# Performance work log

Hardware: AMD Instinct MI355X
Metric: run time of the kernel (lower is better)

Reference implementation:

```python
"""One inference step (1 layer) of a hybrid decoder with parallel head groups (Hymba-style).

The layer reads one RMS-normalised input and applies a single combined input projection. Its columns are
partitioned between two mixers:
  A: RetNet multi-scale retention (8 heads, chunkwise-recurrent form, per-head RMS norm, swish gate)
  B: sliding-window (128) grouped-query softmax attention (8 q heads, 2 kv heads) with learned per-head
     sinks, QK-norm and ALiBi, computed in banded 128-query blocks.
The two mixer outputs are concatenated and passed through one output projection, followed by a residual
connection. Then pre-RMSNorm, a squared-ReLU MLP (4*D_MODEL) and another residual.

Inputs:
  x_prompt     (BATCH, SEQ, D_MODEL)              prompt tokens at positions 0..SEQ-1
  x_sample     (DEC_BATCH, DEC_SEQ, D_MODEL)      decode tokens at positions PAST_LEN..PAST_LEN+DEC_SEQ-1
  state_ret    (DEC_BATCH, N_RET_HEADS, HEAD_DIM, HEAD_DIM)  retention state after PAST_LEN tokens
  cache_swa_k  (DEC_BATCH, min(WINDOW,PAST_LEN), N_SWA_KV, HEAD_DIM)  last window keys (post QK-norm)
  cache_swa_v  (DEC_BATCH, min(WINDOW,PAST_LEN), N_SWA_KV, HEAD_DIM)  last window values
  weights: norm_mix_gain (D), w_in (D, IN_WIDTH), q_norm_gain (HEAD_DIM), k_norm_gain (HEAD_DIM),
           attn_sinks (N_SWA_HEADS), w_out (MIX_WIDTH, D), norm_ffn_gain (D), w_up (D, D_FF), w_down (D_FF, D)

Returns the tuple:
  (y_prompt (BATCH,SEQ,D), y_sample (DEC_BATCH,DEC_SEQ,D),
   state_ret_prompt (BATCH,H_R,HD,HD), cache_swa_k_prompt (BATCH,WINDOW,KV,HD), cache_swa_v_prompt (BATCH,WINDOW,KV,HD),
   state_ret_sample (DEC_BATCH,H_R,HD,HD), cache_swa_k_sample (DEC_BATCH,Wb,KV,HD), cache_swa_v_sample (DEC_BATCH,Wb,KV,HD))
"""
import jax, jax.numpy as jnp
from jax import lax
import numpy as np

D_MODEL = 1024
BATCH = 8
SEQ = 2048
DEPTH = 1
DEC_BATCH = 128
DEC_SEQ = 8
PAST_LEN = 16384

HEAD_DIM = 64
N_RET_HEADS = 8
RET_WIDTH = N_RET_HEADS * HEAD_DIM
N_SWA_HEADS = 8
N_SWA_KV = 2
SWA_GROUP = N_SWA_HEADS // N_SWA_KV
SWA_WIDTH = N_SWA_HEADS * HEAD_DIM
SWA_KV_WIDTH = N_SWA_KV * HEAD_DIM
MIX_WIDTH = RET_WIDTH + SWA_WIDTH
IN_WIDTH = 4 * RET_WIDTH + SWA_WIDTH + 2 * SWA_KV_WIDTH
D_FF = 4 * D_MODEL
WINDOW = 128
RET_CHUNK = 128
EPS = 1e-6
NEG_INF = -1e30


def rms_norm(x, gain=None):
    xf = x.astype(jnp.float32)
    y = xf * lax.rsqrt(jnp.mean(xf * xf, axis=-1, keepdims=True) + EPS)
    if gain is not None:
        y = y * gain.astype(jnp.float32)
    return y.astype(x.dtype)


def retention_log_decay():
    return jnp.log(1.0 - 2.0 ** (-5.0 - jnp.arange(N_RET_HEADS, dtype=jnp.float32)))


def alibi_slopes():
    return 2.0 ** (-8.0 * jnp.arange(1, N_SWA_HEADS + 1, dtype=jnp.float32) / N_SWA_HEADS)


def retention(q, k, v, s0, chunk):
    """Chunkwise-recurrent retention. q,k,v: (B,T,H,D); s0: (B,H,D,D). Exact per-token causal."""
    b, t, h, d = q.shape
    n = t // chunk
    dt = q.dtype
    log_g = retention_log_decay()
    idx = jnp.arange(chunk, dtype=jnp.float32)
    diff = idx[:, None] - idx[None, :]
    intra = jnp.where(diff >= 0, jnp.exp(log_g[:, None, None] * jnp.maximum(diff, 0.0)), 0.0).astype(dt)
    q_decay = jnp.exp(log_g[:, None] * (idx + 1.0)).astype(dt)
    k_decay = jnp.exp(log_g[:, None] * (chunk - 1.0 - idx)).astype(dt)
    s_decay = jnp.exp(log_g * chunk).astype(dt)
    k = k * (d ** -0.5)

    def to_chunks(a):
        return a.reshape(b, n, chunk, h, a.shape[-1]).transpose(1, 0, 3, 2, 4)

    qc, kc, vc = to_chunks(q), to_chunks(k), to_chunks(v)

    def step(s, inp):
        qi, ki, vi = inp
        scores = jnp.einsum('bhld,bhmd->bhlm', qi, ki) * intra
        o = (jnp.einsum('bhlm,bhme->bhle', scores, vi)
             + jnp.einsum('bhld,bhde->bhle', qi * q_decay[..., None], s))
        s = s * s_decay[:, None, None] + jnp.einsum('bhld,bhle->bhde', ki * k_decay[..., None], vi)
        return s, o

    s, o = lax.scan(step, s0.astype(dt), (qc, kc, vc))
    o = o.transpose(1, 0, 3, 2, 4).reshape(b, t, h, v.shape[-1])
    return o, s


def sink_softmax(scores, sinks):
    """scores (..., KV, G, Q, S) float32; sinks (H,). Softmax with an extra per-head sink logit, sink column dropped."""
    sink = sinks.astype(jnp.float32).reshape(N_SWA_KV, SWA_GROUP)[:, :, None, None]
    sink_col = jnp.broadcast_to(sink, scores.shape[:-1] + (1,))
    p = jax.nn.softmax(jnp.concatenate([scores, sink_col], axis=-1), axis=-1)
    return p[..., :-1]


def swa_prompt(q, k, v, sinks):
    """Banded sliding-window GQA. q (B,T,H,D); k,v (B,T,KV,D). Each 128-query block reads its own and the previous block."""
    b, t, h, d = q.shape
    w = WINDOW
    n = t // w
    qb = q.reshape(b, n, w, N_SWA_KV, SWA_GROUP, d)
    kb = k.reshape(b, n, w, N_SWA_KV, d)
    vb = v.reshape(b, n, w, N_SWA_KV, d)
    pad = jnp.zeros_like(kb[:, :1])
    kk = jnp.concatenate([jnp.concatenate([pad, kb[:, :-1]], axis=1), kb], axis=2)
    vv = jnp.concatenate([jnp.concatenate([pad.astype(vb.dtype), vb[:, :-1]], axis=1), vb], axis=2)
    i = jnp.arange(w)[:, None]
    j = jnp.arange(2 * w)[None, :]
    dist = w + i - j
    key_pos = jnp.arange(n)[:, None, None] * w - w + j[None]
    valid = (dist >= 0)[None] & (dist < w)[None] & (key_pos >= 0)
    slopes = alibi_slopes().reshape(N_SWA_KV, SWA_GROUP)[:, :, None, None]
    scores = jnp.einsum('bnqkgd,bnskd->bnkgqs', qb, kk).astype(jnp.float32) * (d ** -0.5)
    scores = scores - slopes * dist.astype(jnp.float32)
    scores = jnp.where(valid[None, :, None, None], scores, NEG_INF)
    probs = sink_softmax(scores, sinks).astype(v.dtype)
    out = jnp.einsum('bnkgqs,bnskd->bnqkgd', probs, vv)
    return out.reshape(b, t, h * d)


def swa_sample(q, k, v, kbuf, vbuf, sinks):
    """Decode sliding-window GQA over the window buffer plus the new tokens."""
    b, t, h, d = q.shape
    wb = kbuf.shape[1]
    kk = jnp.concatenate([kbuf.astype(k.dtype), k], axis=1)
    vv = jnp.concatenate([vbuf.astype(v.dtype), v], axis=1)
    i = jnp.arange(t)[:, None]
    j = jnp.arange(wb + t)[None, :]
    dist = wb + i - j
    valid = (dist >= 0) & (dist < WINDOW)
    slopes = alibi_slopes().reshape(N_SWA_KV, SWA_GROUP)[:, :, None, None]
    qg = q.reshape(b, t, N_SWA_KV, SWA_GROUP, d)
    scores = jnp.einsum('bqkgd,bskd->bkgqs', qg, kk).astype(jnp.float32) * (d ** -0.5)
    scores = scores - slopes * dist.astype(jnp.float32)
    scores = jnp.where(valid, scores, NEG_INF)
    probs = sink_softmax(scores, sinks).astype(v.dtype)
    out = jnp.einsum('bkgqs,bskd->bqkgd', probs, vv).reshape(b, t, h * d)
    return out, kk[:, -wb:], vv[:, -wb:]


def decoder_layer(x, ret_state, win_k, win_v, norm_mix_gain, w_in, q_norm_gain, k_norm_gain,
                  attn_sinks, w_out, norm_ffn_gain, w_up, w_down):
    b, t, _ = x.shape
    hn = rms_norm(x, norm_mix_gain)
    proj = hn @ w_in
    cuts = np.cumsum([RET_WIDTH] * 4 + [SWA_WIDTH, SWA_KV_WIDTH]).tolist()
    q_r, k_r, v_r, g_r, q_s, k_s, v_s = jnp.split(proj, cuts, axis=-1)

    q_r = q_r.reshape(b, t, N_RET_HEADS, HEAD_DIM)
    k_r = k_r.reshape(b, t, N_RET_HEADS, HEAD_DIM)
    v_r = v_r.reshape(b, t, N_RET_HEADS, HEAD_DIM)
    if ret_state is None:
        ret_state = jnp.zeros((b, N_RET_HEADS, HEAD_DIM, HEAD_DIM), x.dtype)
    chunk = RET_CHUNK if t % RET_CHUNK == 0 else t
    o_r, new_ret = retention(q_r, k_r, v_r, ret_state, chunk)
    o_r = rms_norm(o_r).reshape(b, t, RET_WIDTH) * jax.nn.silu(g_r)

    q_s = rms_norm(q_s.reshape(b, t, N_SWA_HEADS, HEAD_DIM), q_norm_gain)
    k_s = rms_norm(k_s.reshape(b, t, N_SWA_KV, HEAD_DIM), k_norm_gain)
    v_s = v_s.reshape(b, t, N_SWA_KV, HEAD_DIM)
    if win_k is None:
        o_s = swa_prompt(q_s, k_s, v_s, attn_sinks)
        new_k, new_v = k_s[:, -WINDOW:], v_s[:, -WINDOW:]
    else:
        o_s, new_k, new_v = swa_sample(q_s, k_s, v_s, win_k, win_v, attn_sinks)

    h = x + jnp.concatenate([o_r, o_s], axis=-1) @ w_out
    hf = rms_norm(h, norm_ffn_gain)
    h = h + jnp.square(jax.nn.relu(hf @ w_up)) @ w_down
    return h, new_ret, new_k, new_v


def setup_inputs(seed: int = 0) -> dict:
    key = jax.random.key(seed)
    ks = jax.random.split(key, 14)
    wb = min(WINDOW, PAST_LEN)
    f32 = jnp.float32
    return {
        "x_prompt": jax.random.normal(ks[0], (BATCH, SEQ, D_MODEL), f32),
        "x_sample": jax.random.normal(ks[1], (DEC_BATCH, DEC_SEQ, D_MODEL), f32),
        "state_ret": 0.5 * jax.random.normal(ks[2], (DEC_BATCH, N_RET_HEADS, HEAD_DIM, HEAD_DIM), f32),
        "cache_swa_k": jax.random.normal(ks[3], (DEC_BATCH, wb, N_SWA_KV, HEAD_DIM), f32),
        "cache_swa_v": jax.random.normal(ks[4], (DEC_BATCH, wb, N_SWA_KV, HEAD_DIM), f32),
        "norm_mix_gain": 1.0 + 0.02 * jax.random.normal(ks[5], (D_MODEL,), f32),
        "w_in": jax.random.normal(ks[6], (D_MODEL, IN_WIDTH), f32) * D_MODEL ** -0.5,
        "q_norm_gain": 1.0 + 0.02 * jax.random.normal(ks[7], (HEAD_DIM,), f32),
        "k_norm_gain": 1.0 + 0.02 * jax.random.normal(ks[8], (HEAD_DIM,), f32),
        "attn_sinks": jax.random.normal(ks[9], (N_SWA_HEADS,), f32),
        "w_out": jax.random.normal(ks[10], (MIX_WIDTH, D_MODEL), f32) * MIX_WIDTH ** -0.5,
        "norm_ffn_gain": 1.0 + 0.02 * jax.random.normal(ks[11], (D_MODEL,), f32),
        "w_up": jax.random.normal(ks[12], (D_MODEL, D_FF), f32) * D_MODEL ** -0.5,
        "w_down": jax.random.normal(ks[13], (D_FF, D_MODEL), f32) * D_FF ** -0.5,
    }


def reference(x_prompt, x_sample, state_ret, cache_swa_k, cache_swa_v, norm_mix_gain, w_in,
              q_norm_gain, k_norm_gain, attn_sinks, w_out, norm_ffn_gain, w_up, w_down):
    y_prompt, y_sample = x_prompt, x_sample
    for _ in range(DEPTH):
        y_prompt, ret_p, k_p, v_p = decoder_layer(
            y_prompt, None, None, None, norm_mix_gain, w_in, q_norm_gain, k_norm_gain,
            attn_sinks, w_out, norm_ffn_gain, w_up, w_down)
        y_sample, ret_s, k_s, v_s = decoder_layer(
            y_sample, state_ret, cache_swa_k, cache_swa_v, norm_mix_gain, w_in, q_norm_gain,
            k_norm_gain, attn_sinks, w_out, norm_ffn_gain, w_up, w_down)
    return (y_prompt, y_sample, ret_p, k_p, v_p, ret_s, k_s, v_s)
```

## Files before the change

kernel.hip:

```cpp
#include <hip/hip_runtime.h>
#include <hip/hip_cooperative_groups.h>
#include <cstdio>
#include <cstdint>
namespace cg = cooperative_groups;
namespace pg8 {
#define PG8_LAS __attribute__((address_space(3)))
typedef unsigned short bf16_t;
typedef short bf16x8 __attribute__((ext_vector_type(8)));
typedef float f32x4 __attribute__((ext_vector_type(4)));
typedef unsigned u32x4 __attribute__((ext_vector_type(4)));
constexpr int BM = 256, BK = 64, HALF = 128, HTB = HALF * BK * 2  , STAGE_BYTES = 8 * HTB, NXCD = 8, WGM = 8;

__host__ __device__ __forceinline__ int lds_byte(int r, int c) { const int st = (r >> 4) * 2 + (c >> 5), rr = r & 15, cc = c & 31, ob = rr * 64 + cc * 2; return st * 1024 + (ob ^ (((ob >> 9) & 1) << 5)); }
__host__ __device__ __forceinline__ void stage_rc(int b, int& R, int& C) { const int st = b / 1024, sb = b % 1024, swz = sb ^ (((sb >> 9) & 1) << 5); R = (st >> 1) * 16 + swz / 64; C = (st & 1) * 32 + (swz % 64) / 2; }
__host__ __device__ __forceinline__ int perm32(int rho) { const int n = rho >> 4, i = rho & 15; return 8 * (i >> 2) + 4 * n + (i & 3); }

struct Unit { int pm, pn, k0, nt; };
struct Gemm { const bf16_t* A; const bf16_t* Bt; int M, N, K; };

struct StaticOrder {
    int nM, nN, nwg, G, c, ntk;
    __host__ __device__ void init(int M, int N, int K, int G_, int c_) { nM = M / BM; nN = N / BM; nwg = nM * nN; G = G_; c = c_; ntk = K / BK; }
    __host__ __device__ bool next(int i, Unit& u) const { return at((long)i * G + c, u); }
    __host__ __device__ bool at(long L, Unit& u) const {
// ... 234 lines not shown
constexpr int MP = 16384, MS = 1024, M = MP + MS;
constexpr int C_QR = 0, C_KR = 512, C_VR = 1024, C_GR = 1536, C_QS = 2048, C_KS = 2560, C_VS = 2688;
constexpr size_t O_RETP = 17825792, O_KP = 18087936, O_VP = 18219008, O_RETS = 18350080, O_KS = 22544384, O_VS = 24641536;
constexpr size_t MiB = 1u << 20;
constexpr size_t WS_CTL = 0, WS_WIN = 1 * MiB, WS_WOUT = 7 * MiB, WS_WUP = 9 * MiB, WS_WDN = 17 * MiB;
constexpr size_t WS_XN = 25 * MiB;
constexpr size_t WS_PROJ = 59 * MiB;
constexpr size_t WS_MIX = 153 * MiB;
constexpr size_t WS_U = 59 * MiB;
constexpr size_t WS_UST = 196 * MiB;
constexpr size_t WS_PART = 212 * MiB;
constexpr size_t WS_BAR = 131072;
constexpr int LDS_BYTES = 147456;
constexpr float EPS = 1e-6f, LOG2E = 1.4426950408889634f;

__device__ __forceinline__ unsigned pkbf(float lo, float hi) { return pg8::cvt_pk_bf16(lo, hi); }
__device__ __forceinline__ float bflo(unsigned u) { return __uint_as_float(u << 16); }
__device__ __forceinline__ float bfhi(unsigned u) { return __uint_as_float(u & 0xffff0000u); }
__device__ __forceinline__ float bf2f(bf16_t h) { return __uint_as_float((unsigned)h << 16); }
__device__ __forceinline__ void unpack8(const u32x4 v, float (&f)[8]) { f[0] = bflo(v.x); f[1] = bfhi(v.x); f[2] = bflo(v.y); f[3] = bfhi(v.y); f[4] = bflo(v.z); f[5] = bfhi(v.z); f[6] = bflo(v.w); f[7] = bfhi(v.w); }
__device__ __forceinline__ u32x4 pack8(const float (&f)[8]) { u32x4 o; o.x = pkbf(f[0], f[1]); o.y = pkbf(f[2], f[3]); o.z = pkbf(f[4], f[5]); o.w = pkbf(f[6], f[7]); return o; }
__device__ __forceinline__ bf16x8 ldsr128(const lds8* p) { return *(const LAS bf16x8*)p; }
__device__ __forceinline__ void ldsw128(lds8* p, u32x4 v) { *(LAS u32x4*)p = v; }
__device__ __forceinline__ void ldsw64(lds8* p, u32x2 v) { *(LAS u32x2*)p = v; }
__device__ __forceinline__ void ldsw16(lds8* p, unsigned v) { *(LAS unsigned short*)p = (unsigned short)v; }
__device__ __forceinline__ f32x4 mfma16(bf16x8 a, bf16x8 b, f32x4 c) { return __builtin_amdgcn_mfma_f32_16x16x32_bf16(a, b, c, 0, 0, 0); }
__device__ __forceinline__ float wave_sum(float v) {
#pragma unroll
    for (int o = 1; o < 64; o <<= 1) v += __shfl_xor(v, o);
    return v;
}
__device__ __forceinline__ float wave_max(float v) {
#pragma unroll
    for (int o = 1; o < 64; o <<= 1) v = fmaxf(v, __shfl_xor(v, o));
    return v;
}
__device__ __forceinline__ float ex2(float x) { return __builtin_amdgcn_exp2f(x); }

__device__ __forceinline__ void transpose_item(const float* __restrict__ W, int K, int N, bf16_t* __restrict__ WT, const float* __restrict__ gain, LAS float* scr, int item, int lane) {
    const int nblk = N / 32, kb = item / nblk, nb = item % nblk, k0 = 64 * kb, n0 = 32 * nb;
#pragma unroll 8
    for (int i = 0; i < 32; ++i) { const int kk = 2 * i + (lane >> 5); const float g = gain ? gain[k0 + kk] : 1.f; scr[kk * 33 + (lane & 31)] = W[(size_t)(k0 + kk) * N + n0 + (lane & 31)] * g; }
    asm volatile("s_waitcnt lgkmcnt(0)" ::: "memory");
    const int c = lane & 7;
#pragma unroll
    for (int j = 0; j < 4; ++j) { const int n = (lane >> 3) + 8 * j; const LAS float* s = scr + (8 * c) * 33 + n;
        u32x4 o; o.x = pkbf(s[0 * 33], s[1 * 33]); o.y = pkbf(s[2 * 33], s[3 * 33]); o.z = pkbf(s[4 * 33], s[5 * 33]); o.w = pkbf(s[6 * 33], s[7 * 33]);
        *(u32x4*)(WT + (size_t)(n0 + n) * K + k0 + 8 * c) = o; }
    asm volatile("s_waitcnt lgkmcnt(0)" ::: "memory");
}
__device__ __forceinline__ void rms_row_to_bf16(const float* __restrict__ xrow, const float* __restrict__ gain, bf16_t* __restrict__ orow, int lane) {
    const f32x4* xr = (const f32x4*)xrow + lane; const f32x4* gr = (const f32x4*)gain + lane;
    f32x4 v[4]; float s = 0.f;
#pragma unroll
    for (int j = 0; j < 4; ++j) { v[j] = xr[64 * j]; s += (v[j].x * v[j].x + v[j].y * v[j].y) + (v[j].z * v[j].z + v[j].w * v[j].w); }
    const float rstd = 1.0f / sqrtf(wave_sum(s) * (1.f / D) + EPS);
    u32x2* o8 = (u32x2*)orow + lane;
#pragma unroll
    for (int j = 0; j < 4; ++j) { const f32x4 g = gr[64 * j]; u32x2 o; o.x = pkbf(v[j].x * rstd * g.x, v[j].y * rstd * g.y); o.y = pkbf(v[j].z * rstd * g.z, v[j].w * rstd * g.w); o8[64 * j] = o; }
}

__device__ __forceinline__ void swa_prompt_item(lds8* lds, const bf16_t* __restrict__ proj, bf16_t* __restrict__ mix, float* __restrict__ out,
                                                const float* __restrict__ qg, const float* __restrict__ kg, const float* __restrict__ sinks, int b, int n, int kvh, int h0, int nh) {
    const int tid = threadIdx.x, lane = tid & 63, w = __builtin_amdgcn_readfirstlane(tid >> 6), r = lane & 15, q = lane >> 4;
    constexpr int KS = 0, KSTR = 144, VT = 36864, VSTR = 528, QS = 70656, QSTR = 144, PS = 89088, PSTR = 336, PWAVE = 5376;
    const size_t rowb = (size_t)b * 2048;
    for (int idx = tid; idx < 2048; idx += 512) {
        const int row = idx >> 3, seg = idx & 7, t = (n - 1) * 128 + row;
        float kf[8]; u32x4 vr = (u32x4){0u, 0u, 0u, 0u};
        if (t >= 0) { const bf16_t* p = proj + (rowb + t) * INW + C_KS + kvh * 64 + seg * 8; const u32x4 kr = *(const u32x4*)p; vr = *(const u32x4*)(p + 128); unpack8(kr, kf); }
        else {
#pragma unroll
            for (int e = 0; e < 8; ++e) kf[e] = 0.f; }
        float ss = 0.f;
#pragma unroll
        for (int e = 0; e < 8; ++e) ss += kf[e] * kf[e];
        ss += __shfl_xor(ss, 1); ss += __shfl_xor(ss, 2); ss += __shfl_xor(ss, 4);
        const float rstd = 1.0f / sqrtf(ss * (1.f / 64.f) + EPS);
#pragma unroll
        for (int e = 0; e < 8; ++e) kf[e] *= rstd * kg[seg * 8 + e];
        ldsw128(lds + KS + row * KSTR + seg * 16, pack8(kf));
        lds8* vt = lds + VT + (seg * 8) * VSTR + row * 2;
        ldsw16(vt + 0 * VSTR, vr.x & 0xffffu); ldsw16(vt + 1 * VSTR, vr.x >> 16); ldsw16(vt + 2 * VSTR, vr.y & 0xffffu); ldsw16(vt + 3 * VSTR, vr.y >> 16);
        ldsw16(vt + 4 * VSTR, vr.z & 0xffffu); ldsw16(vt + 5 * VSTR, vr.z >> 16); ldsw16(vt + 6 * VSTR, vr.w & 0xffffu); ldsw16(vt + 7 * VSTR, vr.w >> 16);
        if (n == 15 && h0 == 0 && row >= 128) {
            const size_t dst = ((size_t)(b * 128 + row - 128) * 2 + kvh) * 64 + seg * 8;
            float vf[8]; unpack8(vr, vf);
            *(f32x4*)(out + O_KP + dst) = (f32x4){kf[0], kf[1], kf[2], kf[3]}; *(f32x4*)(out + O_KP + dst + 4) = (f32x4){kf[4], kf[5], kf[6], kf[7]};
            *(f32x4*)(out + O_VP + dst) = (f32x4){vf[0], vf[1], vf[2], vf[3]}; *(f32x4*)(out + O_VP + dst + 4) = (f32x4){vf[4], vf[5], vf[6], vf[7]};
        }
    }
    for (int hh = h0; hh < h0 + nh; ++hh) {
        const int head = kvh * 4 + hh;
        __syncthreads();
        for (int idx = tid; idx < 1024; idx += 512) {
            const int row = idx >> 3, seg = idx & 7;
            const bf16_t* p = proj + (rowb + n * 128 + row) * INW + C_QS + head * 64 + seg * 8;
            float qf[8]; unpack8(*(const u32x4*)p, qf);
            float ss = 0.f;
// ... 34 lines not shown
            for (int i = 0; i < 4; ++i) { const float p = ex2(sc[j][i] - mx); sc[j][i] = p; sum += p; }
        sum += __shfl_xor(sum, 16); sum += __shfl_xor(sum, 32);
        const float inv = 1.0f / (sum + ex2(sink2 - mx));
        lds8* pw = lds + PS + w * PWAVE + r * PSTR;
#pragma unroll
        for (int j = 0; j < 9; ++j) { const int slot = j + (w & 1); u32x2 v; v.x = pkbf(sc[j][0] * inv, sc[j][1] * inv); v.y = pkbf(sc[j][2] * inv, sc[j][3] * inv); ldsw64(pw + (slot * 16 + 4 * q) * 2, v); }
        { const int zs = (w & 1) ? 0 : 9; ldsw64(pw + (zs * 16 + 4 * q) * 2, (u32x2){0u, 0u}); }
        f32x4 o[4];
#pragma unroll
        for (int et = 0; et < 4; ++et) o[et] = (f32x4){0.f, 0.f, 0.f, 0.f};
        const int s0 = 16 * (w & ~1);
#pragma unroll
        for (int ks = 0; ks < 5; ++ks) {
            const bf16x8 yp = ldsr128(pw + (32 * ks + 8 * q) * 2);
#pragma unroll
            for (int et = 0; et < 4; ++et) o[et] = mfma16(ldsr128(lds + VT + (16 * et + r) * VSTR + (s0 + 32 * ks + 8 * q) * 2), yp, o[et]);
        }
        bf16_t* op = mix + (rowb + n * 128 + qi) * 1024 + 512 + head * 64 + 4 * q;
#pragma unroll
        for (int et = 0; et < 4; ++et) { u32x2 v; v.x = pkbf(o[et][0], o[et][1]); v.y = pkbf(o[et][2], o[et][3]); *(u32x2*)(op + 16 * et) = v; }
    }
    __syncthreads();
}

constexpr int RQ = 0, RK = 18432, RVT = 36864, RKD = 54272, RP = 71680, RST = 106496, RSTR = 144, TSTR = 272;
__device__ __forceinline__ void ret_stage(lds8* lds, const bf16_t* __restrict__ proj, size_t rowbase, int h, float lg2, bool full) {
    const int tid = threadIdx.x;
    for (int idx = tid; idx < 1024; idx += 512) {
        const int row = idx >> 3, seg = idx & 7;
        const bf16_t* p = proj + (rowbase + row) * INW + h * 64 + seg * 8;
        const u32x4 kr = *(const u32x4*)(p + C_KR), vr = *(const u32x4*)(p + C_VR);
        float kf[8]; unpack8(kr, kf);
        const float kd = exp2f(lg2 * (float)(127 - row)) * 0.125f;
        lds8* kt = lds + RKD + (seg * 8) * TSTR + row * 2;
#pragma unroll
        for (int e = 0; e < 8; e += 2) { const unsigned pk = pkbf(kf[e] * kd, kf[e + 1] * kd); ldsw16(kt + e * TSTR, pk & 0xffffu); ldsw16(kt + (e + 1) * TSTR, pk >> 16); }
        lds8* vt = lds + RVT + (seg * 8) * TSTR + row * 2;
        ldsw16(vt + 0 * TSTR, vr.x & 0xffffu); ldsw16(vt + 1 * TSTR, vr.x >> 16); ldsw16(vt + 2 * TSTR, vr.y & 0xffffu); ldsw16(vt + 3 * TSTR, vr.y >> 16);
        ldsw16(vt + 4 * TSTR, vr.z & 0xffffu); ldsw16(vt + 5 * TSTR, vr.z >> 16); ldsw16(vt + 6 * TSTR, vr.w & 0xffffu); ldsw16(vt + 7 * TSTR, vr.w >> 16);
        if (full) {
#pragma unroll
            for (int e = 0; e < 8; ++e) kf[e] *= 0.125f;
            ldsw128(lds + RK + row * RSTR + seg * 16, pack8(kf));
            ldsw128(lds + RQ + row * RSTR + seg * 16, *(const u32x4*)(p + C_QR));
        }
    }
}
__device__ __forceinline__ void ret_state_update(const lds8* lds, f32x4 (&st)[2], int w, int r, int q, float dec) {
    const int et = w >> 1, dt0 = 2 * (w & 1);
    st[0] = st[0] * dec; st[1] = st[1] * dec;
#pragma unroll
    for (int ks = 0; ks < 4; ++ks) {
        const bf16x8 a = ldsr128(lds + RVT + (16 * et + r) * TSTR + (32 * ks + 8 * q) * 2);
#pragma unroll
        for (int t = 0; t < 2; ++t) st[t] = mfma16(a, ldsr128(lds + RKD + (16 * (dt0 + t) + r) * TSTR + (32 * ks + 8 * q) * 2), st[t]);
    }
}
__device__ __forceinline__ void ret_chunk_out(lds8* lds, const bf16_t* __restrict__ proj, bf16_t* __restrict__ mix, size_t rowbase, int h, float lg2, int w, int r, int q) {
    const int l = 16 * w + r;
    const bf16x8 yq0 = ldsr128(lds + RQ + l * RSTR + 16 * q), yq1 = ldsr128(lds + RQ + l * RSTR + 16 * q + 64);
    lds8* prow = lds + RP + l * TSTR;
    for (int mt = 0; mt <= w; ++mt) {
        const lds8* kp = lds + RK + (16 * mt + r) * RSTR + 16 * q;
        f32x4 d = mfma16(ldsr128(kp), yq0, (f32x4){0.f, 0.f, 0.f, 0.f});
        d = mfma16(ldsr128(kp + 64), yq1, d);
        float pv[4];
#pragma unroll
        for (int i = 0; i < 4; ++i) { const int dl = l - (16 * mt + 4 * q + i); pv[i] = (dl >= 0) ? d[i] * exp2f(lg2 * (float)dl) : 0.f; }
        u32x2 v; v.x = pkbf(pv[0], pv[1]); v.y = pkbf(pv[2], pv[3]);
        ldsw64(prow + (16 * mt + 4 * q) * 2, v);
    }
    if ((w & 1) == 0) ldsw64(prow + (16 * (w + 1) + 4 * q) * 2, (u32x2){0u, 0u});
    const int nks = (w + 2) >> 1;
    f32x4 oi[4], oc[4];
#pragma unroll
    for (int et = 0; et < 4; ++et) { oi[et] = (f32x4){0.f, 0.f, 0.f, 0.f}; oc[et] = (f32x4){0.f, 0.f, 0.f, 0.f}; }
    for (int ks = 0; ks < nks; ++ks) {
        const bf16x8 yp = ldsr128(prow + (32 * ks + 8 * q) * 2);
#pragma unroll
        for (int et = 0; et < 4; ++et) oi[et] = mfma16(ldsr128(lds + RVT + (16 * et + r) * TSTR + (32 * ks + 8 * q) * 2), yp, oi[et]);
    }
#pragma unroll
    for (int et = 0; et < 4; ++et) {
        oc[et] = mfma16(ldsr128(lds + RST + (16 * et + r) * RSTR + 16 * q), yq0, oc[et]);
        oc[et] = mfma16(ldsr128(lds + RST + (16 * et + r) * RSTR + 16 * q + 64), yq1, oc[et]);
    }
    const float qd = exp2f(lg2 * (float)(l + 1));
    float ss = 0.f;
#pragma unroll
    for (int et = 0; et < 4; ++et) { oi[et] = oi[et] + oc[et] * qd; ss += (oi[et][0] * oi[et][0] + oi[et][1] * oi[et][1]) + (oi[et][2] * oi[et][2] + oi[et][3] * oi[et][3]); }
    ss += __shfl_xor(ss, 16); ss += __shfl_xor(ss, 32);
    const float rstd = 1.0f / sqrtf(ss * (1.f / 64.f) + EPS);
    const bf16_t* gp = proj + (rowbase + l) * INW + C_GR + h * 64 + 4 * q;
    bf16_t* op = mix + (rowbase + l) * 1024 + h * 64 + 4 * q;
#pragma unroll
    for (int et = 0; et < 4; ++et) {
        const u32x2 gr = *(const u32x2*)(gp + 16 * et);
        const float g0 = bflo(gr.x), g1 = bfhi(gr.x), g2 = bflo(gr.y), g3 = bfhi(gr.y);
        const float s0 = g0 / (1.f + __expf(-g0)), s1 = g1 / (1.f + __expf(-g1)), s2 = g2 / (1.f + __expf(-g2)), s3 = g3 / (1.f + __expf(-g3));
        u32x2 v; v.x = pkbf(oi[et][0] * rstd * s0, oi[et][1] * rstd * s1); v.y = pkbf(oi[et][2] * rstd * s2, oi[et][3] * rstd * s3);
        *(u32x2*)(op + 16 * et) = v;
    }
}
__device__ __forceinline__ float ret_lg2(int h) { return log2f(1.0f - exp2f(-5.0f - (float)h)); }
__device__ __forceinline__ void ret_u_item(lds8* lds, const bf16_t* __restrict__ proj, float* __restrict__ ust, int b, int h, int c) {
    const int tid = threadIdx.x, lane = tid & 63, w = __builtin_amdgcn_readfirstlane(tid >> 6), r = lane & 15, q = lane >> 4;
    ret_stage(lds, proj, (size_t)b * 2048 + 128 * c, h, ret_lg2(h), false);
    __syncthreads();
    f32x4 st[2]; st[0] = (f32x4){0.f, 0.f, 0.f, 0.f}; st[1] = (f32x4){0.f, 0.f, 0.f, 0.f};
    ret_state_update(lds, st, w, r, q, 0.f);
    float* up = ust + ((size_t)((b * 8 + h) * 16 + c) * 16 + w * 2) * 256 + lane * 4;
    *(f32x4*)up = st[0]; *(f32x4*)(up + 256) = st[1];
    __syncthreads();
}
__device__ __forceinline__ void ret_item(lds8* lds, const bf16_t* __restrict__ proj, bf16_t* __restrict__ mix, const float* __restrict__ ust, float* __restrict__ out, int b, int h, int qq) {
    const int tid = threadIdx.x, lane = tid & 63, w = __builtin_amdgcn_readfirstlane(tid >> 6), r = lane & 15, q = lane >> 4;
    const float lg2 = ret_lg2(h), g128 = exp2f(lg2 * 128.f);
    const int et = w >> 1, dt0 = 2 * (w & 1);
    f32x4 st[2]; st[0] = (f32x4){0.f, 0.f, 0.f, 0.f}; st[1] = (f32x4){0.f, 0.f, 0.f, 0.f};
    for (int j = 0; j < 4 * qq; ++j) {
        const float* up = ust + ((size_t)((b * 8 + h) * 16 + j) * 16 + w * 2) * 256 + lane * 4;
        st[0] = st[0] * g128 + *(const f32x4*)up; st[1] = st[1] * g128 + *(const f32x4*)(up + 256);
    }
    for (int cc = 0; cc < 4; ++cc) {
        const size_t rowbase = (size_t)b * 2048 + 128 * (4 * qq + cc);
#pragma unroll
        for (int t = 0; t < 2; ++t)
#pragma unroll
            for (int i = 0; i < 4; ++i) ldsw16(lds + RST + (16 * et + 4 * q + i) * RSTR + (16 * (dt0 + t) + r) * 2, pkbf(st[t][i], 0.f) & 0xffffu);
        ret_stage(lds, proj, rowbase, h, lg2, true);
        __syncthreads();
        ret_chunk_out(lds, proj, mix, rowbase, h, lg2, w, r, q);
        ret_state_update(lds, st, w, r, q, g128);
        __syncthreads();
    }
    if (qq == 3) {
#pragma unroll
        for (int t = 0; t < 2; ++t) *(f32x4*)(out + O_RETP + ((size_t)(b * 8 + h) * 64 + 16 * (dt0 + t) + r) * 64 + 16 * et + 4 * q) = st[t];
    }
}

__device__ __forceinline__ void sample_item(lds8* lds, const bf16_t* __restrict__ proj, bf16_t* __restrict__ mix, float* __restrict__ out, const float* __restrict__ state_ret,
                                            const float* __restrict__ cache_k, const float* __restrict__ cache_v, const float* __restrict__ qg, const float* __restrict__ kg, const float* __restrict__ sinks, int b) {
    const int tid = threadIdx.x, lane = tid & 63, w = __builtin_amdgcn_readfirstlane(tid >> 6);
    LAS float* Kf = (LAS float*)(lds);
    LAS float* Vf = (LAS float*)(lds + 35360);
    LAS float* Qf = (LAS float*)(lds + 70176);
    LAS float* Pf = (LAS float*)(lds + 78368);
    const size_t Rs = (size_t)MP + b * 8;
    for (int kvh = 0; kvh < 2; ++kvh) {
        __syncthreads();
        for (int idx = tid; idx < 2048; idx += 512) {
            const int j = idx >> 4, c4 = idx & 15;
            const size_t src = ((size_t)(b * 128 + j) * 2 + kvh) * 64 + c4 * 4;
// ... 168 lines not shown
            asm volatile("s_waitcnt vmcnt(0)" ::: "memory");
        } else {
            XB_SPIN(xb_ld(&bar[XB_XGEN(b.x)]) == gen, bar);
            __builtin_amdgcn_fence(__ATOMIC_ACQUIRE, "agent");
            asm volatile("s_waitcnt vmcnt(0)" ::: "memory");
        }
    }
    __syncthreads();
}

struct Args { const float* in[14]; float* out; unsigned char* ws; };
#ifndef PHM
#define PHM 0x7f
#endif
constexpr int SWA_HS = 2;
constexpr int NI_SWA = 8 * 16 * 2 * (4 / SWA_HS), NI_U = 8 * 8 * 15, NI_SMP = 128, NI_A = NI_SWA + NI_U + NI_SMP;

typedef const __attribute__((address_space(4))) Args* kargs_t;
__device__ __forceinline__ kargs_t argp() { kargs_t p = (kargs_t)__builtin_amdgcn_kernarg_segment_ptr(); asm volatile("" : "+s"(p)); return p; }

__global__ void __launch_bounds__(512, 2) fwd_kernel(Args a_unused) {
    extern __shared__ __attribute__((aligned(16))) unsigned char lds_raw[];
    lds8* lds = (lds8*)lds_raw;
    cg::grid_group grid = cg::this_grid();
    const int tid = threadIdx.x, lane = tid & 63, wave = __builtin_amdgcn_readfirstlane(tid >> 6);
    const int G = gridDim.x, bid = blockIdx.x;
    volatile LAS unsigned* bst = (volatile LAS unsigned*)(lds + LDS_BYTES - 64);
    if (tid < 2) bst[tid] = 0u;
    { kargs_t ap = argp(); unsigned* bw = (unsigned*)(ap->ws + WS_BAR); if (bid == 0) for (int i = tid; i < XCD_BAR_WORDS; i += 512) bw[i] = 0u; }
    __syncthreads();

// ... 21 lines not shown
    grid.sync();
    XcdBarrier bar; { kargs_t ap = argp(); bar = xcd_barrier_post((unsigned*)(ap->ws + WS_BAR), bst); }
#define GSYNC() xcd_barrier(bar)

    if (PHM & 2) {
        kargs_t ap = argp(); unsigned char* ws = ap->ws;
        pg8::Gemm g{(const bf16_t*)(ws + WS_XN), (const bf16_t*)(ws + WS_WIN), M, INW, D}; pg8::StaticOrder S; S.init(M, INW, D, G, bid);
        pg8::EpiBf16<0> E{(bf16_t*)(ws + WS_PROJ), INW, nullptr};
        pg8::gemm_phase<pg8::EpiBf16<0>, pg8::StaticOrder, true, true>(lds, g, S, E);
    }
    GSYNC();

#ifdef DUPA
    for (int rep = 0; rep < 2; ++rep) { if (rep) GSYNC();
#endif
    if (PHM & 4) for (int it = bid; it < NI_A; it += G) {
        kargs_t ap = argp(); unsigned char* ws = ap->ws;
        const bf16_t* PROJ = (const bf16_t*)(ws + WS_PROJ);
        if (it < NI_SWA) {
            constexpr int HP = 4 / SWA_HS;
            const int hp = it % HP, kvh = (it / HP) & 1, n = (it / (2 * HP)) & 15, b = it / (32 * HP);
            swa_prompt_item(lds, PROJ, (bf16_t*)(ws + WS_MIX), ap->out, ap->in[7], ap->in[8], ap->in[9], b, n, kvh, hp * SWA_HS, SWA_HS);
        } else if (it < NI_SWA + NI_U) {
            const int r = it - NI_SWA, c = r % 15, h = (r / 15) & 7, b = r / 120;
            ret_u_item(lds, PROJ, (float*)(ws + WS_UST), b, h, c);
        } else {
            sample_item(lds, PROJ, (bf16_t*)(ws + WS_MIX), ap->out, ap->in[2], ap->in[3], ap->in[4], ap->in[7], ap->in[8], ap->in[9], it - NI_SWA - NI_U);
        }
    }
#ifdef DUPA
    }
#endif
    GSYNC();

#ifdef DUPB
    for (int rep = 0; rep < 2; ++rep) { if (rep) GSYNC();
#endif
    if (PHM & 8) for (int it = bid; it < 256; it += G) {
        kargs_t ap = argp(); unsigned char* ws = ap->ws;
        ret_item(lds, (const bf16_t*)(ws + WS_PROJ), (bf16_t*)(ws + WS_MIX), (const float*)(ws + WS_UST), ap->out, it >> 5, (it >> 2) & 7, it & 3);
    }
#ifdef DUPB
// ... 61 lines not shown
```

Measured before the change: 757.1 us.

## Use ds_read_tr transposed LDS loads and split decode items into SWA and retention

V tiles, decayed K tiles and the retention state are now stored row-major in LDS with 128-bit writes. Transposed MFMA operands are then read with ds_read_tr16_b64, replacing the scattered 16-bit transposing stores. The single decode sample item is split into separate sliding-window-attention and retention items, doubling the decode item count to spread it over more blocks. The SWA, U-state and sample loops are also separated into their own grid-stride loops with optional repeat macros, and pkbf now uses a vector convert builtin.

```diff
diff --git a/kernel.hip b/kernel.hip
--- a/kernel.hip
+++ b/kernel.hip
@@ -272,7 +272,8 @@
 constexpr int LDS_BYTES = 147456;
 constexpr float EPS = 1e-6f, LOG2E = 1.4426950408889634f;
 
-__device__ __forceinline__ unsigned pkbf(float lo, float hi) { return pg8::cvt_pk_bf16(lo, hi); }
+typedef float f32x2_t __attribute__((ext_vector_type(2))); typedef __bf16 bf16x2_t __attribute__((ext_vector_type(2)));
+__device__ __forceinline__ unsigned pkbf(float lo, float hi) { const f32x2_t v = {lo, hi}; const bf16x2_t b = __builtin_convertvector(v, bf16x2_t); return __builtin_bit_cast(unsigned, b); }
 __device__ __forceinline__ float bflo(unsigned u) { return __uint_as_float(u << 16); }
 __device__ __forceinline__ float bfhi(unsigned u) { return __uint_as_float(u & 0xffff0000u); }
 __device__ __forceinline__ float bf2f(bf16_t h) { return __uint_as_float((unsigned)h << 16); }
@@ -294,6 +295,14 @@
     return v;
 }
 __device__ __forceinline__ float ex2(float x) { return __builtin_amdgcn_exp2f(x); }
+typedef short s16x4 __attribute__((ext_vector_type(4)));
+constexpr int TRS = 144;
+__device__ __forceinline__ int tr_off(int lane) { return (8 * (lane >> 4) + ((lane & 15) >> 2)) * TRS + 8 * (lane & 3); }
+__device__ __forceinline__ bf16x8 ldstr(const lds8* tile  , int troff) {
+    const s16x4 lo = __builtin_amdgcn_ds_read_tr16_b64_v4i16((LAS s16x4*)(tile + troff));
+    const s16x4 hi = __builtin_amdgcn_ds_read_tr16_b64_v4i16((LAS s16x4*)(tile + troff + 4 * TRS));
+    return (bf16x8){lo[0], lo[1], lo[2], lo[3], hi[0], hi[1], hi[2], hi[3]};
+}
 
 __device__ __forceinline__ void transpose_item(const float* __restrict__ W, int K, int N, bf16_t* __restrict__ WT, const float* __restrict__ gain, LAS float* scr, int item, int lane) {
     const int nblk = N / 32, kb = item / nblk, nb = item % nblk, k0 = 64 * kb, n0 = 32 * nb;
@@ -321,7 +330,8 @@
 __device__ __forceinline__ void swa_prompt_item(lds8* lds, const bf16_t* __restrict__ proj, bf16_t* __restrict__ mix, float* __restrict__ out,
                                                 const float* __restrict__ qg, const float* __restrict__ kg, const float* __restrict__ sinks, int b, int n, int kvh, int h0, int nh) {
     const int tid = threadIdx.x, lane = tid & 63, w = __builtin_amdgcn_readfirstlane(tid >> 6), r = lane & 15, q = lane >> 4;
-    constexpr int KS = 0, KSTR = 144, VT = 36864, VSTR = 528, QS = 70656, QSTR = 144, PS = 89088, PSTR = 336, PWAVE = 5376;
+    constexpr int KS = 0, KSTR = 144, VS = 36864, QS = 73728, QSTR = 144, PS = 92160, PSTR = 336, PWAVE = 5376;
+    const int troff = tr_off(lane);
     const size_t rowb = (size_t)b * 2048;
     for (int idx = tid; idx < 2048; idx += 512) {
         const int row = idx >> 3, seg = idx & 7, t = (n - 1) * 128 + row;
@@ -338,9 +348,7 @@
 #pragma unroll
         for (int e = 0; e < 8; ++e) kf[e] *= rstd * kg[seg * 8 + e];
         ldsw128(lds + KS + row * KSTR + seg * 16, pack8(kf));
-        lds8* vt = lds + VT + (seg * 8) * VSTR + row * 2;
-        ldsw16(vt + 0 * VSTR, vr.x & 0xffffu); ldsw16(vt + 1 * VSTR, vr.x >> 16); ldsw16(vt + 2 * VSTR, vr.y & 0xffffu); ldsw16(vt + 3 * VSTR, vr.y >> 16);
-        ldsw16(vt + 4 * VSTR, vr.z & 0xffffu); ldsw16(vt + 5 * VSTR, vr.z >> 16); ldsw16(vt + 6 * VSTR, vr.w & 0xffffu); ldsw16(vt + 7 * VSTR, vr.w >> 16);
+        ldsw128(lds + VS + row * TRS + seg * 16, vr);
         if (n == 15 && h0 == 0 && row >= 128) {
             const size_t dst = ((size_t)(b * 128 + row - 128) * 2 + kvh) * 64 + seg * 8;
             float vf[8]; unpack8(vr, vf);
@@ -405,7 +413,7 @@
         for (int ks = 0; ks < 5; ++ks) {
             const bf16x8 yp = ldsr128(pw + (32 * ks + 8 * q) * 2);
 #pragma unroll
-            for (int et = 0; et < 4; ++et) o[et] = mfma16(ldsr128(lds + VT + (16 * et + r) * VSTR + (s0 + 32 * ks + 8 * q) * 2), yp, o[et]);
+            for (int et = 0; et < 4; ++et) o[et] = mfma16(ldstr(lds + VS + (s0 + 32 * ks) * TRS + 32 * et, troff), yp, o[et]);
         }
         bf16_t* op = mix + (rowb + n * 128 + qi) * 1024 + 512 + head * 64 + 4 * q;
 #pragma unroll
@@ -414,21 +422,19 @@
     __syncthreads();
 }
 
-constexpr int RQ = 0, RK = 18432, RVT = 36864, RKD = 54272, RP = 71680, RST = 106496, RSTR = 144, TSTR = 272;
+constexpr int RQ = 0, RK = 18432, RKD = 36864, RV = 55296, RP = 73728, RS = 108544, RSTR = 144, TSTR = 272;
 __device__ __forceinline__ void ret_stage(lds8* lds, const bf16_t* __restrict__ proj, size_t rowbase, int h, float lg2, bool full) {
     const int tid = threadIdx.x;
     for (int idx = tid; idx < 1024; idx += 512) {
         const int row = idx >> 3, seg = idx & 7;
         const bf16_t* p = proj + (rowbase + row) * INW + h * 64 + seg * 8;
         const u32x4 kr = *(const u32x4*)(p + C_KR), vr = *(const u32x4*)(p + C_VR);
-        float kf[8]; unpack8(kr, kf);
+        float kf[8], kdv[8]; unpack8(kr, kf);
         const float kd = exp2f(lg2 * (float)(127 - row)) * 0.125f;
-        lds8* kt = lds + RKD + (seg * 8) * TSTR + row * 2;
-#pragma unroll
-        for (int e = 0; e < 8; e += 2) { const unsigned pk = pkbf(kf[e] * kd, kf[e + 1] * kd); ldsw16(kt + e * TSTR, pk & 0xffffu); ldsw16(kt + (e + 1) * TSTR, pk >> 16); }
-        lds8* vt = lds + RVT + (seg * 8) * TSTR + row * 2;
-        ldsw16(vt + 0 * TSTR, vr.x & 0xffffu); ldsw16(vt + 1 * TSTR, vr.x >> 16); ldsw16(vt + 2 * TSTR, vr.y & 0xffffu); ldsw16(vt + 3 * TSTR, vr.y >> 16);
-        ldsw16(vt + 4 * TSTR, vr.z & 0xffffu); ldsw16(vt + 5 * TSTR, vr.z >> 16); ldsw16(vt + 6 * TSTR, vr.w & 0xffffu); ldsw16(vt + 7 * TSTR, vr.w >> 16);
+#pragma unroll
+        for (int e = 0; e < 8; ++e) kdv[e] = kf[e] * kd;
+        ldsw128(lds + RKD + row * RSTR + seg * 16, pack8(kdv));
+        ldsw128(lds + RV + row * RSTR + seg * 16, vr);
         if (full) {
 #pragma unroll
             for (int e = 0; e < 8; ++e) kf[e] *= 0.125f;
@@ -437,17 +443,17 @@
         }
     }
 }
-__device__ __forceinline__ void ret_state_update(const lds8* lds, f32x4 (&st)[2], int w, int r, int q, float dec) {
+__device__ __forceinline__ void ret_state_update(const lds8* lds, f32x4 (&st)[2], int w, int troff, float dec) {
     const int et = w >> 1, dt0 = 2 * (w & 1);
     st[0] = st[0] * dec; st[1] = st[1] * dec;
 #pragma unroll
     for (int ks = 0; ks < 4; ++ks) {
-        const bf16x8 a = ldsr128(lds + RVT + (16 * et + r) * TSTR + (32 * ks + 8 * q) * 2);
-#pragma unroll
-        for (int t = 0; t < 2; ++t) st[t] = mfma16(a, ldsr128(lds + RKD + (16 * (dt0 + t) + r) * TSTR + (32 * ks + 8 * q) * 2), st[t]);
-    }
-}
-__device__ __forceinline__ void ret_chunk_out(lds8* lds, const bf16_t* __restrict__ proj, bf16_t* __restrict__ mix, size_t rowbase, int h, float lg2, int w, int r, int q) {
+        const bf16x8 a = ldstr(lds + RV + (32 * ks) * RSTR + 32 * et, troff);
+#pragma unroll
+        for (int t = 0; t < 2; ++t) st[t] = mfma16(a, ldstr(lds + RKD + (32 * ks) * RSTR + 32 * (dt0 + t), troff), st[t]);
+    }
+}
+__device__ __forceinline__ void ret_chunk_out(lds8* lds, const bf16_t* __restrict__ proj, bf16_t* __restrict__ mix, size_t rowbase, int h, float lg2, int w, int r, int q, int troff) {
     const int l = 16 * w + r;
     const bf16x8 yq0 = ldsr128(lds + RQ + l * RSTR + 16 * q), yq1 = ldsr128(lds + RQ + l * RSTR + 16 * q + 64);
     lds8* prow = lds + RP + l * TSTR;
@@ -469,12 +475,12 @@
     for (int ks = 0; ks < nks; ++ks) {
         const bf16x8 yp = ldsr128(prow + (32 * ks + 8 * q) * 2);
 #pragma unroll
-        for (int et = 0; et < 4; ++et) oi[et] = mfma16(ldsr128(lds + RVT + (16 * et + r) * TSTR + (32 * ks + 8 * q) * 2), yp, oi[et]);
+        for (int et = 0; et < 4; ++et) oi[et] = mfma16(ldstr(lds + RV + (32 * ks) * RSTR + 32 * et, troff), yp, oi[et]);
     }
 #pragma unroll
     for (int et = 0; et < 4; ++et) {
-        oc[et] = mfma16(ldsr128(lds + RST + (16 * et + r) * RSTR + 16 * q), yq0, oc[et]);
-        oc[et] = mfma16(ldsr128(lds + RST + (16 * et + r) * RSTR + 16 * q + 64), yq1, oc[et]);
+        oc[et] = mfma16(ldstr(lds + RS + 32 * et, troff), yq0, oc[et]);
+        oc[et] = mfma16(ldstr(lds + RS + 32 * RSTR + 32 * et, troff), yq1, oc[et]);
     }
     const float qd = exp2f(lg2 * (float)(l + 1));
     float ss = 0.f;
@@ -499,7 +505,7 @@
     ret_stage(lds, proj, (size_t)b * 2048 + 128 * c, h, ret_lg2(h), false);
     __syncthreads();
     f32x4 st[2]; st[0] = (f32x4){0.f, 0.f, 0.f, 0.f}; st[1] = (f32x4){0.f, 0.f, 0.f, 0.f};
-    ret_state_update(lds, st, w, r, q, 0.f);
+    ret_state_update(lds, st, w, tr_off(lane), 0.f);
     float* up = ust + ((size_t)((b * 8 + h) * 16 + c) * 16 + w * 2) * 256 + lane * 4;
     *(f32x4*)up = st[0]; *(f32x4*)(up + 256) = st[1];
     __syncthreads();
@@ -507,7 +513,7 @@
 __device__ __forceinline__ void ret_item(lds8* lds, const bf16_t* __restrict__ proj, bf16_t* __restrict__ mix, const float* __restrict__ ust, float* __restrict__ out, int b, int h, int qq) {
     const int tid = threadIdx.x, lane = tid & 63, w = __builtin_amdgcn_readfirstlane(tid >> 6), r = lane & 15, q = lane >> 4;
     const float lg2 = ret_lg2(h), g128 = exp2f(lg2 * 128.f);
-    const int et = w >> 1, dt0 = 2 * (w & 1);
+    const int et = w >> 1, dt0 = 2 * (w & 1), troff = tr_off(lane);
     f32x4 st[2]; st[0] = (f32x4){0.f, 0.f, 0.f, 0.f}; st[1] = (f32x4){0.f, 0.f, 0.f, 0.f};
     for (int j = 0; j < 4 * qq; ++j) {
         const float* up = ust + ((size_t)((b * 8 + h) * 16 + j) * 16 + w * 2) * 256 + lane * 4;
@@ -516,19 +522,169 @@
     for (int cc = 0; cc < 4; ++cc) {
         const size_t rowbase = (size_t)b * 2048 + 128 * (4 * qq + cc);
 #pragma unroll
-        for (int t = 0; t < 2; ++t)
-#pragma unroll
-            for (int i = 0; i < 4; ++i) ldsw16(lds + RST + (16 * et + 4 * q + i) * RSTR + (16 * (dt0 + t) + r) * 2, pkbf(st[t][i], 0.f) & 0xffffu);
+        for (int t = 0; t < 2; ++t) { u32x2 v; v.x = pkbf(st[t][0], st[t][1]); v.y = pkbf(st[t][2], st[t][3]); ldsw64(lds + RS + (16 * (dt0 + t) + r) * RSTR + (16 * et + 4 * q) * 2, v); }
         ret_stage(lds, proj, rowbase, h, lg2, true);
         __syncthreads();
-        ret_chunk_out(lds, proj, mix, rowbase, h, lg2, w, r, q);
-        ret_state_update(lds, st, w, r, q, g128);
+        ret_chunk_out(lds, proj, mix, rowbase, h, lg2, w, r, q, troff);
+        ret_state_update(lds, st, w, troff, g128);
         __syncthreads();
     }
     if (qq == 3) {
 #pragma unroll
         for (int t = 0; t < 2; ++t) *(f32x4*)(out + O_RETP + ((size_t)(b * 8 + h) * 64 + 16 * (dt0 + t) + r) * 64 + 16 * et + 4 * q) = st[t];
     }
+}
+
+__device__ __forceinline__ void sample_swa_item(lds8* lds, const bf16_t* __restrict__ proj, bf16_t* __restrict__ mix, float* __restrict__ out,
+                                                const float* __restrict__ cache_k, const float* __restrict__ cache_v, const float* __restrict__ qg, const float* __restrict__ kg, const float* __restrict__ sinks, int b) {
+    const int tid = threadIdx.x, lane = tid & 63, w = __builtin_amdgcn_readfirstlane(tid >> 6), r = lane & 15, q = lane >> 4, troff = tr_off(lane);
+    constexpr int SK = 0, SKH = 144 * 144, SV = 2 * SKH, SVH = 160 * 144, SQ = SV + 2 * SVH, SP = SQ + 64 * 144, PSTR = 336, PWAVE = 5376;
+    const size_t Rs = (size_t)MP + b * 8;
+    for (int idx = tid; idx < 2048; idx += 512) {
+        const int seg = idx & 7, kvh = (idx >> 3) & 1, j = idx >> 4;
+        const size_t src = ((size_t)(b * 128 + j) * 2 + kvh) * 64 + seg * 8;
+        const f32x4 k0 = *(const f32x4*)(cache_k + src), k1 = *(const f32x4*)(cache_k + src + 4), v0 = *(const f32x4*)(cache_v + src), v1 = *(const f32x4*)(cache_v + src + 4);
+        u32x4 kp, vp; kp.x = pkbf(k0[0], k0[1]); kp.y = pkbf(k0[2], k0[3]); kp.z = pkbf(k1[0], k1[1]); kp.w = pkbf(k1[2], k1[3]);
+        vp.x = pkbf(v0[0], v0[1]); vp.y = pkbf(v0[2], v0[3]); vp.z = pkbf(v1[0], v1[1]); vp.w = pkbf(v1[2], v1[3]);
+        ldsw128(lds + SK + kvh * SKH + j * TRS + seg * 16, kp); ldsw128(lds + SV + kvh * SVH + j * TRS + seg * 16, vp);
+        if (j >= 8) { const size_t dst = ((size_t)(b * 128 + j - 8) * 2 + kvh) * 64 + seg * 8;
+            *(f32x4*)(out + O_KS + dst) = k0; *(f32x4*)(out + O_KS + dst + 4) = k1; *(f32x4*)(out + O_VS + dst) = v0; *(f32x4*)(out + O_VS + dst + 4) = v1; }
+    }
+    {
+        const int rowq = tid >> 3, seg = tid & 7, kvh = rowq >> 5, g = (rowq >> 3) & 3, i = rowq & 7;
+        const bf16_t* p = proj + (Rs + i) * INW + C_QS + (kvh * 4 + g) * 64 + seg * 8;
+        float qf[8]; unpack8(*(const u32x4*)p, qf);
+        float ss = 0.f;
+#pragma unroll
+        for (int e = 0; e < 8; ++e) ss += qf[e] * qf[e];
+        ss += __shfl_xor(ss, 1); ss += __shfl_xor(ss, 2); ss += __shfl_xor(ss, 4);
+        const float rstd = (0.125f * LOG2E) / sqrtf(ss * (1.f / 64.f) + EPS);
+#pragma unroll
+        for (int e = 0; e < 8; ++e) qf[e] *= rstd * qg[seg * 8 + e];
+        ldsw128(lds + SQ + rowq * TRS + seg * 16, pack8(qf));
+    }
+    if (tid < 128) {
+        const int seg = tid & 7, i = (tid >> 3) & 7, kvh = tid >> 6;
+        const bf16_t* p = proj + (Rs + i) * INW + C_KS + kvh * 64 + seg * 8;
+        const u32x4 vr = *(const u32x4*)(p + 128);
+        float kf[8], vf[8]; unpack8(*(const u32x4*)p, kf); unpack8(vr, vf);
+        float ss = 0.f;
+#pragma unroll
+        for (int e = 0; e < 8; ++e) ss += kf[e] * kf[e];
+        ss += __shfl_xor(ss, 1); ss += __shfl_xor(ss, 2); ss += __shfl_xor(ss, 4);
+        const float rstd = 1.0f / sqrtf(ss * (1.f / 64.f) + EPS);
+#pragma unroll
+        for (int e = 0; e < 8; ++e) kf[e] *= rstd * kg[seg * 8 + e];
+        ldsw128(lds + SK + kvh * SKH + (128 + i) * TRS + seg * 16, pack8(kf)); ldsw128(lds + SV + kvh * SVH + (128 + i) * TRS + seg * 16, vr);
+        const size_t dst = ((size_t)(b * 128 + 120 + i) * 2 + kvh) * 64 + seg * 8;
+        *(f32x4*)(out + O_KS + dst) = (f32x4){kf[0], kf[1], kf[2], kf[3]}; *(f32x4*)(out + O_KS + dst + 4) = (f32x4){kf[4], kf[5], kf[6], kf[7]};
+        *(f32x4*)(out + O_VS + dst) = (f32x4){vf[0], vf[1], vf[2], vf[3]}; *(f32x4*)(out + O_VS + dst + 4) = (f32x4){vf[4], vf[5], vf[6], vf[7]};
+    }
+    for (int i = tid; i < 2 * (8 + 24) * 9; i += 512) {
+        const int kvh = i / 288, rr = (i % 288) / 9, c = i % 9;
+        lds8* p = (rr < 8) ? lds + SK + kvh * SKH + (136 + rr) * TRS + c * 16 : lds + SV + kvh * SVH + (136 + rr - 8) * TRS + c * 16;
+        ldsw128(p, (u32x4){0u, 0u, 0u, 0u});
+    }
+    __syncthreads();
+    if (w < 4) {
+        const int kvh = w >> 1, qt = w & 1, head = kvh * 4 + qt * 2 + (r >> 3), i = r & 7;
+        const float slope2 = exp2f(-(float)(head + 1)) * LOG2E, sink2 = sinks[head] * LOG2E;
+        const lds8* qp = lds + SQ + (kvh * 32 + qt * 16 + r) * TRS + 16 * q;
+        const bf16x8 yq0 = ldsr128(qp), yq1 = ldsr128(qp + 64);
+        f32x4 sc[9];
+#pragma unroll
+        for (int kt = 0; kt < 9; ++kt) {
+            const lds8* kp = lds + SK + kvh * SKH + (16 * kt + r) * TRS + 16 * q;
+            sc[kt] = mfma16(ldsr128(kp), yq0, (f32x4){0.f, 0.f, 0.f, 0.f});
+            sc[kt] = mfma16(ldsr128(kp + 64), yq1, sc[kt]);
+        }
+        float mx = sink2;
+#pragma unroll
+        for (int kt = 0; kt < 9; ++kt)
+#pragma unroll
+            for (int ii = 0; ii < 4; ++ii) {
+                const int key = 16 * kt + 4 * q + ii, dist = 128 + i - key;
+                const float v = (dist >= 0 && dist < 128) ? sc[kt][ii] - slope2 * (float)dist : -1e30f;
+                sc[kt][ii] = v; mx = fmaxf(mx, v);
+            }
+        mx = fmaxf(mx, __shfl_xor(mx, 16)); mx = fmaxf(mx, __shfl_xor(mx, 32));
+        float sum = 0.f;
+#pragma unroll
+        for (int kt = 0; kt < 9; ++kt)
+#pragma unroll
+            for (int ii = 0; ii < 4; ++ii) { const float p = ex2(sc[kt][ii] - mx); sc[kt][ii] = p; sum += p; }
+        sum += __shfl_xor(sum, 16); sum += __shfl_xor(sum, 32);
+        const float inv = 1.0f / (sum + ex2(sink2 - mx));
+        lds8* pw = lds + SP + w * PWAVE + r * PSTR;
+#pragma unroll
+        for (int kt = 0; kt < 9; ++kt) { u32x2 v; v.x = pkbf(sc[kt][0] * inv, sc[kt][1] * inv); v.y = pkbf(sc[kt][2] * inv, sc[kt][3] * inv); ldsw64(pw + (kt * 16 + 4 * q) * 2, v); }
+        ldsw64(pw + (9 * 16 + 4 * q) * 2, (u32x2){0u, 0u});
+        f32x4 o[4];
+#pragma unroll
+        for (int et = 0; et < 4; ++et) o[et] = (f32x4){0.f, 0.f, 0.f, 0.f};
+#pragma unroll
+        for (int ks = 0; ks < 5; ++ks) {
+            const bf16x8 yp = ldsr128(pw + (32 * ks + 8 * q) * 2);
+#pragma unroll
+            for (int et = 0; et < 4; ++et) o[et] = mfma16(ldstr(lds + SV + kvh * SVH + (32 * ks) * TRS + 32 * et, troff), yp, o[et]);
+        }
+        bf16_t* op = mix + (Rs + i) * 1024 + 512 + head * 64 + 4 * q;
+#pragma unroll
+        for (int et = 0; et < 4; ++et) { u32x2 v; v.x = pkbf(o[et][0], o[et][1]); v.y = pkbf(o[et][2], o[et][3]); *(u32x2*)(op + 16 * et) = v; }
+    }
+    __syncthreads();
+}
+__device__ __forceinline__ void sample_ret_item(lds8* lds, const bf16_t* __restrict__ proj, bf16_t* __restrict__ mix, float* __restrict__ out, const float* __restrict__ state_ret, int b) {
+    const int tid = threadIdx.x, lane = tid & 63, w = __builtin_amdgcn_readfirstlane(tid >> 6);
+    const size_t Rs = (size_t)MP + b * 8;
+    const int h = w;
+    LAS float* qf = (LAS float*)(lds + w * 4608); LAS float* kf = qf + 512; LAS float* scl = kf + 512;
+    const float lg2 = ret_lg2(h);
+    float v[8], gg[8];
+#pragma unroll
+    for (int l = 0; l < 8; ++l) {
+        const bf16_t* p = proj + (Rs + l) * INW + h * 64 + lane;
+        qf[l * 64 + lane] = bf2f(p[C_QR]); kf[l * 64 + lane] = 0.125f * bf2f(p[C_KR]); v[l] = bf2f(p[C_VR]); gg[l] = bf2f(p[C_GR]);
+    }
+    float S[64];
+    const float* sp = state_ret + ((size_t)(b * 8 + h) * 64) * 64 + lane;
+#pragma unroll
+    for (int d = 0; d < 64; ++d) S[d] = sp[d * 64];
+    {
+        const int l = lane >> 3, m = lane & 7; float dot = 0.f;
+        const LAS f32x4* q4 = (const LAS f32x4*)(qf + l * 64); const LAS f32x4* k4 = (const LAS f32x4*)(kf + m * 64);
+#pragma unroll
+        for (int d4 = 0; d4 < 16; ++d4) { const f32x4 a = q4[d4], c = k4[d4]; dot += (a[0] * c[0] + a[1] * c[1]) + (a[2] * c[2] + a[3] * c[3]); }
+        scl[lane] = (m <= l) ? dot * exp2f(lg2 * (float)(l - m)) : 0.f;
+    }
+#pragma unroll
+    for (int l = 0; l < 8; ++l) {
+        float cross = 0.f, intra = 0.f;
+        const LAS f32x4* q4 = (const LAS f32x4*)(qf + l * 64);
+#pragma unroll
+        for (int d4 = 0; d4 < 16; ++d4) { const f32x4 a = q4[d4]; cross += (a[0] * S[4 * d4] + a[1] * S[4 * d4 + 1]) + (a[2] * S[4 * d4 + 2] + a[3] * S[4 * d4 + 3]); }
+        const LAS f32x4* s4 = (const LAS f32x4*)(scl + l * 8); const f32x4 sa = s4[0], sb = s4[1];
+        intra = (sa[0] * v[0] + sa[1] * v[1]) + (sa[2] * v[2] + sa[3] * v[3]) + (sb[0] * v[4] + sb[1] * v[5]) + (sb[2] * v[6] + sb[3] * v[7]);
+        const float o = intra + exp2f(lg2 * (float)(l + 1)) * cross;
+        const float ss = wave_sum(o * o);
+        const float rstd = 1.0f / sqrtf(ss * (1.f / 64.f) + EPS);
+        const float gl = gg[l], sil = gl / (1.f + __expf(-gl));
+        mix[(Rs + l) * 1024 + h * 64 + lane] = (bf16_t)(pkbf(o * rstd * sil, 0.f) & 0xffffu);
+    }
+    const float g8 = exp2f(lg2 * 8.f);
+#pragma unroll
+    for (int d = 0; d < 64; ++d) S[d] *= g8;
+#pragma unroll
+    for (int m = 0; m < 8; ++m) {
+        const float vk = v[m] * exp2f(lg2 * (float)(7 - m));
+        const LAS f32x4* k4 = (const LAS f32x4*)(kf + m * 64);
+#pragma unroll
+        for (int d4 = 0; d4 < 16; ++d4) { const f32x4 c = k4[d4]; S[4 * d4] += c[0] * vk; S[4 * d4 + 1] += c[1] * vk; S[4 * d4 + 2] += c[2] * vk; S[4 * d4 + 3] += c[3] * vk; }
+    }
+    float* op = out + O_RETS + ((size_t)(b * 8 + h) * 64) * 64 + lane;
+#pragma unroll
+    for (int d = 0; d < 64; ++d) op[d * 64] = S[d];
+    __syncthreads();
 }
 
 __device__ __forceinline__ void sample_item(lds8* lds, const bf16_t* __restrict__ proj, bf16_t* __restrict__ mix, float* __restrict__ out, const float* __restrict__ state_ret,
@@ -727,7 +883,7 @@
 #define PHM 0x7f
 #endif
 constexpr int SWA_HS = 2;
-constexpr int NI_SWA = 8 * 16 * 2 * (4 / SWA_HS), NI_U = 8 * 8 * 15, NI_SMP = 128, NI_A = NI_SWA + NI_U + NI_SMP;
+constexpr int NI_SWA = 8 * 16 * 2 * (4 / SWA_HS), NI_U = 8 * 8 * 15, NI_SMP = 256;
 
 typedef const __attribute__((address_space(4))) Args* kargs_t;
 __device__ __forceinline__ kargs_t argp() { kargs_t p = (kargs_t)__builtin_amdgcn_kernarg_segment_ptr(); asm volatile("" : "+s"(p)); return p; }
@@ -779,18 +935,43 @@
 #ifdef DUPA
     for (int rep = 0; rep < 2; ++rep) { if (rep) GSYNC();
 #endif
-    if (PHM & 4) for (int it = bid; it < NI_A; it += G) {
-        kargs_t ap = argp(); unsigned char* ws = ap->ws;
-        const bf16_t* PROJ = (const bf16_t*)(ws + WS_PROJ);
-        if (it < NI_SWA) {
+#ifndef REP_SWA
+#define REP_SWA 1
+#endif
+#ifndef REP_U
+#define REP_U 1
+#endif
+#ifndef REP_SMP
+#define REP_SMP 1
+#endif
+    if (PHM & 4) {
+        for (int rep = 0; rep < REP_SWA; ++rep)
+        for (int it = bid; it < NI_SWA; it += G) {
+            kargs_t ap = argp(); unsigned char* ws = ap->ws;
             constexpr int HP = 4 / SWA_HS;
             const int hp = it % HP, kvh = (it / HP) & 1, n = (it / (2 * HP)) & 15, b = it / (32 * HP);
-            swa_prompt_item(lds, PROJ, (bf16_t*)(ws + WS_MIX), ap->out, ap->in[7], ap->in[8], ap->in[9], b, n, kvh, hp * SWA_HS, SWA_HS);
-        } else if (it < NI_SWA + NI_U) {
-            const int r = it - NI_SWA, c = r % 15, h = (r / 15) & 7, b = r / 120;
-            ret_u_item(lds, PROJ, (float*)(ws + WS_UST), b, h, c);
-        } else {
-            sample_item(lds, PROJ, (bf16_t*)(ws + WS_MIX), ap->out, ap->in[2], ap->in[3], ap->in[4], ap->in[7], ap->in[8], ap->in[9], it - NI_SWA - NI_U);
+            swa_prompt_item(lds, (const bf16_t*)(ws + WS_PROJ), (bf16_t*)(ws + WS_MIX), ap->out, ap->in[7], ap->in[8], ap->in[9], b, n, kvh, hp * SWA_HS, SWA_HS);
+        }
+        for (int rep = 0; rep < REP_U; ++rep)
+        for (int it = bid; it < NI_U; it += G) {
+            kargs_t ap = argp(); unsigned char* ws = ap->ws;
+            const int c = it % 15, h = (it / 15) & 7, b = it / 120;
+            ret_u_item(lds, (const bf16_t*)(ws + WS_PROJ), (float*)(ws + WS_UST), b, h, c);
+        }
+        for (int rep = 0; rep < REP_SMP; ++rep)
+        for (int it = bid; it < NI_SMP; it += G) {
+            kargs_t ap = argp(); unsigned char* ws = ap->ws;
+#if defined(TESTSEL) && TESTSEL == 3
+            if (it < 128) { sample_swa_item(lds, (const bf16_t*)(ws + WS_PROJ), (bf16_t*)(ws + WS_MIX), ap->out, ap->in[3], ap->in[4], ap->in[7], ap->in[8], ap->in[9], it);
+                sample_ret_item(lds, (const bf16_t*)(ws + WS_PROJ), (bf16_t*)(ws + WS_MIX), ap->out, ap->in[2], it); }
+#elif defined(TESTSEL)
+            if (it < 128) { sample_item(lds, (const bf16_t*)(ws + WS_PROJ), (bf16_t*)(ws + WS_MIX), ap->out, ap->in[2], ap->in[3], ap->in[4], ap->in[7], ap->in[8], ap->in[9], it);
+                if (TESTSEL == 1) sample_ret_item(lds, (const bf16_t*)(ws + WS_PROJ), (bf16_t*)(ws + WS_MIX), ap->out, ap->in[2], it);
+                else sample_swa_item(lds, (const bf16_t*)(ws + WS_PROJ), (bf16_t*)(ws + WS_MIX), ap->out, ap->in[3], ap->in[4], ap->in[7], ap->in[8], ap->in[9], it); }
+#else
+            if (it < 128) sample_swa_item(lds, (const bf16_t*)(ws + WS_PROJ), (bf16_t*)(ws + WS_MIX), ap->out, ap->in[3], ap->in[4], ap->in[7], ap->in[8], ap->in[9], it);
+            else sample_ret_item(lds, (const bf16_t*)(ws + WS_PROJ), (bf16_t*)(ws + WS_MIX), ap->out, ap->in[2], it - 128);
+#endif
         }
     }
 #ifdef DUPA
```

Measured after the change: 690.6 us. -8.8%, faster.
